# Kernel optimization log

Measured on AMD Instinct MI355X. Metric: run time of the kernel, lower is better.

## Reference

```python
"""Bidirectional hybrid encoder trunk (Hymba-style parallel head groups), DEPTH layers.

Each layer:
  h = RMSNorm(x)
  one combined input projection h @ w_in -> columns partitioned into
    group A: windowed GQA (8 q heads, 2 kv heads, dim 64, +/-128 window, learned per-head sink logit)
    group B: differential attention (4 heads, q/k halves of dim 64, values of dim 128, learned lambda)
  QK-norm (per-head RMSNorm) + rotary (theta 1e4, full head dim) on all q/k
  group outputs concatenated over heads -> one output projection -> residual add
  h = RMSNorm(x); ConvGLU channel mixer: up-proj -> centred depthwise conv (width 3) on gate branch
    -> SiLU(gate) * value -> down-proj -> residual add
Input  x: (BATCH, SEQ, D_MODEL) float32; per-layer parameters stacked on a leading DEPTH axis.
Output:   (BATCH, SEQ, D_MODEL).
"""
import math
import jax, jax.numpy as jnp
from jax import lax
import numpy as np

D_MODEL = 1024
BATCH = 8
SEQ = 2048
DEPTH = 2

HEAD_DIM = 64
SWA_Q_HEADS = 8
SWA_KV_HEADS = 2
WINDOW = 128
BLOCK = 128
DIFF_HEADS = 4
DIFF_QK_DIM = 64
DIFF_V_DIM = 2 * DIFF_QK_DIM
D_FF = ((8 * D_MODEL // 3 + 127) // 128) * 128
CONV_WIDTH = 3
ROPE_THETA = 10000.0
EPS = 1e-6
NEG = -1e30

SWA_Q = SWA_Q_HEADS * HEAD_DIM
SWA_KV = SWA_KV_HEADS * HEAD_DIM
DIFF_Q = DIFF_HEADS * 2 * DIFF_QK_DIM
DIFF_V = DIFF_HEADS * DIFF_V_DIM
IN_COLS = SWA_Q + 2 * SWA_KV + 2 * DIFF_Q + DIFF_V
MIX_WIDTH = SWA_Q + DIFF_V


def rmsnorm(x, g):
    xf = x.astype(jnp.float32)
    y = xf * lax.rsqrt(jnp.mean(xf * xf, axis=-1, keepdims=True) + EPS)
    return (y * g.astype(jnp.float32)).astype(x.dtype)


def rope_tables(seq, dim):
    inv = 1.0 / (ROPE_THETA ** (jnp.arange(0, dim, 2, dtype=jnp.float32) / dim))
    ang = jnp.arange(seq, dtype=jnp.float32)[:, None] * inv[None, :]
    return jnp.cos(ang), jnp.sin(ang)


def apply_rope(x, cos, sin):
    x1, x2 = jnp.split(x.astype(jnp.float32), 2, axis=-1)
    c = cos[None, :, None, :]
    s = sin[None, :, None, :]
    return jnp.concatenate([x1 * c - x2 * s, x2 * c + x1 * s], axis=-1).astype(x.dtype)


def windowed_gqa_sink(q, k, v, sink):
    B, S, Hq, D = q.shape
    Hkv = k.shape[2]
    G = Hq // Hkv
    nb = S // BLOCK
    qb = q.reshape(B, nb, BLOCK, Hkv, G, D)

    def band(t):
        tp = jnp.pad(t, ((0, 0), (BLOCK, BLOCK), (0, 0), (0, 0)))
        tb = tp.reshape(B, nb + 2, BLOCK, Hkv, D)
        return jnp.concatenate([tb[:, :-2], tb[:, 1:-1], tb[:, 2:]], axis=2)

    kb, vb = band(k), band(v)
    scores = jnp.einsum('bnqhgd,bnkhd->bnhgqk', qb, kb,
                        preferred_element_type=jnp.float32) * (D ** -0.5)
    qpos = jnp.arange(nb)[:, None] * BLOCK + jnp.arange(BLOCK)[None, :]
    kpos = (jnp.arange(nb)[:, None] - 1) * BLOCK + jnp.arange(3 * BLOCK)[None, :]
    rel = kpos[:, None, :] - qpos[:, :, None]
    valid = (jnp.abs(rel) <= WINDOW) & (kpos[:, None, :] >= 0) & (kpos[:, None, :] < S)
    scores = jnp.where(valid[None, :, None, None], scores, NEG)
    sink_l = sink.astype(jnp.float32).reshape(Hkv, G)[None, None, :, :, None, None]
    m = jnp.maximum(jnp.max(scores, axis=-1, keepdims=True), sink_l)
    p = jnp.exp(scores - m)
    p = p / (jnp.sum(p, axis=-1, keepdims=True) + jnp.exp(sink_l - m))
    out = jnp.einsum('bnhgqk,bnkhd->bnqhgd', p.astype(v.dtype), vb)
    return out.reshape(B, S, Hq, D)


def diff_attention(q, k, v, lam):
    B, S, H, _, Dk = q.shape
    nb = S // BLOCK
    qb = jnp.moveaxis(q.reshape(B, nb, BLOCK, H, 2, Dk), 1, 0)
    scale = Dk ** -0.5

    def one_block(qi):
        s = jnp.einsum('bqhcd,bkhcd->bhcqk', qi, k,
                       preferred_element_type=jnp.float32) * scale
        p = jax.nn.softmax(s, axis=-1)
        w = p[:, :, 0] - lam * p[:, :, 1]
        return jnp.einsum('bhqk,bkhd->bqhd', w.astype(v.dtype), v)

    out = lax.map(one_block, qb)
    return jnp.moveaxis(out, 0, 1).reshape(B, S, H, v.shape[-1])


def centred_dwconv(x, w, b):
    S = x.shape[1]
    half = CONV_WIDTH // 2
    xp = jnp.pad(x, ((0, 0), (half, half), (0, 0)))
    out = b
    for j in range(CONV_WIDTH):
        out = out + xp[:, j:j + S, :] * w[j]
    return out


def setup_inputs(seed: int = 0) -> dict:
    key = jax.random.key(seed)
    ks = jax.random.split(key, 20)
    f32 = jnp.float32
    nrm = lambda k, shp, sc: jax.random.normal(k, shp, f32) * sc
    L = DEPTH
    return {
        "x": nrm(ks[0], (BATCH, SEQ, D_MODEL), 1.0),
        "g_attn": 1.0 + nrm(ks[1], (L, D_MODEL), 0.02),
        "w_in": nrm(ks[2], (L, D_MODEL, IN_COLS), D_MODEL ** -0.5),
        "qn_a": 1.0 + nrm(ks[3], (L, HEAD_DIM), 0.02),
        "kn_a": 1.0 + nrm(ks[4], (L, HEAD_DIM), 0.02),
        "sink": nrm(ks[5], (L, SWA_Q_HEADS), 0.5),
        "qn_b": 1.0 + nrm(ks[6], (L, DIFF_QK_DIM), 0.02),
        "kn_b": 1.0 + nrm(ks[7], (L, DIFF_QK_DIM), 0.02),
        "lq1": nrm(ks[8], (L, DIFF_QK_DIM), 0.1),
        "lk1": nrm(ks[9], (L, DIFF_QK_DIM), 0.1),
        "lq2": nrm(ks[10], (L, DIFF_QK_DIM), 0.1),
        "lk2": nrm(ks[11], (L, DIFF_QK_DIM), 0.1),
        "subln": 1.0 + nrm(ks[12], (L, DIFF_V_DIM), 0.02),
        "w_out": nrm(ks[13], (L, MIX_WIDTH, D_MODEL), MIX_WIDTH ** -0.5),
        "g_ffn": 1.0 + nrm(ks[14], (L, D_MODEL), 0.02),
        "w_up": nrm(ks[15], (L, D_MODEL, 2 * D_FF), D_MODEL ** -0.5),
        "conv_w": nrm(ks[16], (L, CONV_WIDTH, D_FF), CONV_WIDTH ** -0.5),
        "conv_b": nrm(ks[17], (L, D_FF), 0.02),
        "w_down": nrm(ks[18], (L, D_FF, D_MODEL), D_FF ** -0.5),
    }


def reference(x, g_attn, w_in, qn_a, kn_a, sink, qn_b, kn_b, lq1, lk1, lq2, lk2,
              subln, w_out, g_ffn, w_up, conv_w, conv_b, w_down):
    B, S, _ = x.shape
    cos_a, sin_a = rope_tables(S, HEAD_DIM)
    cos_b, sin_b = rope_tables(S, DIFF_QK_DIM)
    offs = np.cumsum([SWA_Q, SWA_KV, SWA_KV, DIFF_Q, DIFF_Q]).tolist()
    for l in range(DEPTH):
        lambda_init = 0.8 - 0.6 * math.exp(-0.3 * l)
        h = rmsnorm(x, g_attn[l])
        proj = jnp.einsum('bsd,dc->bsc', h, w_in[l])
        qa, ka, va, qb, kb, vb = jnp.split(proj, offs, axis=-1)
        qa = apply_rope(rmsnorm(qa.reshape(B, S, SWA_Q_HEADS, HEAD_DIM), qn_a[l]), cos_a, sin_a)
        ka = apply_rope(rmsnorm(ka.reshape(B, S, SWA_KV_HEADS, HEAD_DIM), kn_a[l]), cos_a, sin_a)
        va = va.reshape(B, S, SWA_KV_HEADS, HEAD_DIM)
        ya = windowed_gqa_sink(qa, ka, va, sink[l])
        qb = apply_rope(rmsnorm(qb.reshape(B, S, 2 * DIFF_HEADS, DIFF_QK_DIM), qn_b[l]), cos_b, sin_b)
        kb = apply_rope(rmsnorm(kb.reshape(B, S, 2 * DIFF_HEADS, DIFF_QK_DIM), kn_b[l]), cos_b, sin_b)
        qb = qb.reshape(B, S, DIFF_HEADS, 2, DIFF_QK_DIM)
        kb = kb.reshape(B, S, DIFF_HEADS, 2, DIFF_QK_DIM)
        vb = vb.reshape(B, S, DIFF_HEADS, DIFF_V_DIM)
        lam = (jnp.exp(jnp.sum(lq1[l].astype(jnp.float32) * lk1[l].astype(jnp.float32)))
               - jnp.exp(jnp.sum(lq2[l].astype(jnp.float32) * lk2[l].astype(jnp.float32)))
               + lambda_init)
        yb = diff_attention(qb, kb, vb, lam)
        yb = rmsnorm(yb, subln[l]) * (1.0 - lambda_init)
        y = jnp.concatenate([ya.reshape(B, S, SWA_Q), yb.reshape(B, S, DIFF_V)], axis=-1)
        x = x + jnp.einsum('bsm,md->bsd', y, w_out[l])
        h = rmsnorm(x, g_ffn[l])
        gate, val = jnp.split(jnp.einsum('bsd,df->bsf', h, w_up[l]), 2, axis=-1)
        gate = centred_dwconv(gate, conv_w[l], conv_b[l])
        x = x + jnp.einsum('bsf,fd->bsd', jax.nn.silu(gate) * val, w_down[l])
    return x
```

## Files before the change

kernel.hip:

```cpp
#include <hip/hip_runtime.h>
#include <hip/hip_cooperative_groups.h>
#include <cstdio>
#include <cstdint>
namespace cg = cooperative_groups;
namespace pg8 {
#define PG8_LAS __attribute__((address_space(3)))
typedef unsigned short bf16_t;
typedef short bf16x8 __attribute__((ext_vector_type(8)));
typedef float f32x4 __attribute__((ext_vector_type(4)));
typedef unsigned u32x4 __attribute__((ext_vector_type(4)));
constexpr int BM = 256, BK = 64, HALF = 128, HTB = HALF * BK * 2  , STAGE_BYTES = 8 * HTB, NXCD = 8, WGM = 8;

__host__ __device__ __forceinline__ int lds_byte(int r, int c) { const int st = (r >> 4) * 2 + (c >> 5), rr = r & 15, cc = c & 31, ob = rr * 64 + cc * 2; return st * 1024 + (ob ^ (((ob >> 9) & 1) << 5)); }
__host__ __device__ __forceinline__ void stage_rc(int b, int& R, int& C) { const int st = b / 1024, sb = b % 1024, swz = sb ^ (((sb >> 9) & 1) << 5); R = (st >> 1) * 16 + swz / 64; C = (st & 1) * 32 + (swz % 64) / 2; }
__host__ __device__ __forceinline__ int perm32(int rho) { const int n = rho >> 4, i = rho & 15; return 8 * (i >> 2) + 4 * n + (i & 3); }

struct Unit { int pm, pn; };
struct Gemm { const bf16_t* A; const bf16_t* Bt; int M, N, K; };

struct StaticOrder {
    int nM, nN, nwg, G, c;
    __host__ __device__ void init(int M, int N, int G_, int c_) { nM = M / BM; nN = N / BM; nwg = nM * nN; G = G_; c = c_; }
    __host__ __device__ bool next(int i, Unit& u) const {
        const long L = (long)i * G + c; if (L >= nwg) return false;
        int wgid = (int)L; { const int q = nwg / NXCD, r = nwg % NXCD, xcd = wgid % NXCD, off = wgid / NXCD; wgid = (xcd < r ? xcd * (q + 1) : r * (q + 1) + (xcd - r) * q) + off; }
        const int nig = WGM * nN, gid = wgid / nig, fm = gid * WGM, gsz = (nM - fm) < WGM ? (nM - fm) : WGM;
        u.pm = fm + ((wgid % nig) % gsz); u.pn = (wgid % nig) / gsz; return true;
    }
    __device__ __forceinline__ void a_ready(const Unit&) const {}
    __device__ __forceinline__ void done(const Unit&) const {}
};

__device__ __forceinline__ unsigned cvt_pk_bf16(float lo, float hi) { unsigned r; asm volatile("v_cvt_pk_bf16_f32 %0, %1, %2" : "=v"(r) : "v"(lo), "v"(hi)); return r; }
template <class Epi, class Sched, bool ALIGN_EPI = false, bool SP2 = false>
__device__ __forceinline__ void gemm_phase(PG8_LAS unsigned char* lds, const Gemm g, const Sched& S, const Epi& E) {
    int tid = threadIdx.x; asm volatile("" : "+v"(tid)); const int wid = __builtin_amdgcn_readfirstlane(tid >> 6), lane = tid & 63, wr = wid >> 2, wc = wid & 3, fr = lane & 15, fq = lane >> 4;
    const int K = g.K, nt = K / BK;
    unsigned voffA[2], voffB[2];
#pragma unroll
    for (int i = 0; i < 2; ++i) { int R, C; stage_rc(tid * 16 + i * 8192, R, C); const int Rb = Epi::PERM ? ((R & ~31) + perm32(R & 31)) : R;
        voffA[i] = (unsigned)(R * K + C) * 2u; voffB[i] = (unsigned)(Rb * K + C) * 2u; }
    const size_t kstep = (size_t)(BK * 2);
    const size_t hstep = (size_t)HALF * K * 2;
    const size_t tstep = 2 * hstep;
    const unsigned ldsw = (unsigned)wid * 1024u;
    const int aoff = lds_byte(wr * 64 + fr, fq * 8), boff = lds_byte(wc * 32 + fr, fq * 8);
#define PG8_SA(b, h) (((b) * 2 + (h)) * HTB)
#define PG8_SB(b, h) ((4 + (b) * 2 + (h)) * HTB)
#define PG8_STAGE(bufoff, gbase, voff) do { _Pragma("unroll") for (int _i = 0; _i < 2; ++_i) \
        __builtin_amdgcn_global_load_lds((const unsigned*)((const char*)(gbase) + (voff)[_i]), (PG8_LAS unsigned*)(lds + (bufoff) + ldsw + _i * 8192), 16, 0, 0); } while (0)
#define PG8_LDA(dst, b, h) do { _Pragma("unroll") for (int m = 0; m < 4; ++m) _Pragma("unroll") for (int k = 0; k < 2; ++k) dst[m][k] = *(const PG8_LAS bf16x8*)(lds + PG8_SA(b, h) + aoff + m * 2048 + k * 1024); } while (0)
#define PG8_LDB(dst, b, h) do { _Pragma("unroll") for (int n = 0; n < 2; ++n) _Pragma("unroll") for (int k = 0; k < 2; ++k) dst[n][k] = *(const PG8_LAS bf16x8*)(lds + PG8_SB(b, h) + boff + n * 2048 + k * 1024); } while (0)
#define PG8_MMA(ai, bj, At, Bt) do { __builtin_amdgcn_s_setprio(1); _Pragma("unroll") for (int m = 0; m < 4; ++m) _Pragma("unroll") for (int n = 0; n < 2; ++n) _Pragma("unroll") for (int k = 0; k < 2; ++k) \
        acc[ai][bj][m][n] = __builtin_amdgcn_mfma_f32_16x16x32_bf16(Bt[n][k], At[m][k], acc[ai][bj][m][n], 0, 0, 0); __builtin_amdgcn_s_setprio(0); } while (0)
#define PG8_WAIT_V(n) asm volatile("s_waitcnt vmcnt(" #n ")" ::: "memory")
#define PG8_WAIT_L(n) asm volatile("s_waitcnt lgkmcnt(" #n ")" ::: "memory")
#define PG8_BAR __builtin_amdgcn_s_barrier()
#define PG8_SCHED __builtin_amdgcn_sched_barrier(0)
    Unit cur, nxt; int ui = 0;
    if (!S.next(0, cur)) return;
    f32x4 acc[2][2][4][2];
#pragma unroll
    for (int a = 0; a < 2; ++a)
#pragma unroll
        for (int b = 0; b < 2; ++b)
#pragma unroll
            for (int m = 0; m < 4; ++m)
#pragma unroll
                for (int n = 0; n < 2; ++n) acc[a][b][m][n] = (f32x4){0.f, 0.f, 0.f, 0.f};
    bf16x8 At[4][2], B0[2][2], B1[2][2];
    const char* cA = (const char*)g.A + (size_t)cur.pm * tstep; const char* cB = (const char*)g.Bt + (size_t)cur.pn * tstep;
    S.a_ready(cur);
    if constexpr (SP2) {
        PG8_STAGE(PG8_SB(0, 0), cB, voffB); PG8_STAGE(PG8_SB(0, 1), cB + hstep, voffB); PG8_STAGE(PG8_SA(0, 0), cA, voffA); PG8_STAGE(PG8_SA(0, 1), cA + hstep, voffA);
        if (wr == 1) PG8_BAR;
        PG8_WAIT_V(2); PG8_BAR;
        PG8_STAGE(PG8_SB(1, 0), cB + kstep, voffB); PG8_STAGE(PG8_SA(1, 0), cA + kstep, voffA); PG8_STAGE(PG8_SB(1, 1), cB + hstep + kstep, voffB);
        PG8_WAIT_V(6); PG8_BAR;
    } else {
        PG8_STAGE(PG8_SB(0, 0), cB, voffB); PG8_STAGE(PG8_SA(0, 0), cA, voffA); PG8_STAGE(PG8_SB(0, 1), cB + hstep, voffB); PG8_STAGE(PG8_SA(0, 1), cA + hstep, voffA);
        if (wr == 1) PG8_BAR;
        PG8_WAIT_V(4); PG8_BAR;
        PG8_STAGE(PG8_SB(1, 0), cB + kstep, voffB); PG8_STAGE(PG8_SA(1, 0), cA + kstep, voffA); PG8_STAGE(PG8_SB(1, 1), cB + hstep + kstep, voffB);
        PG8_WAIT_V(6); PG8_BAR;
    }
    for (;;) {
        const bool has_next = S.next(ui + 1, nxt);
        const char* nA = has_next ? (const char*)g.A + (size_t)nxt.pm * tstep : cA; const char* nB = has_next ? (const char*)g.Bt + (size_t)nxt.pn * tstep : cB;
        for (int t = 0; t < nt; t += 2) {
            const bool last = (t == nt - 2);
            const char* a1 = cA + (size_t)(t + 1) * kstep;
            const char* a2 = last ? nA : cA + (size_t)(t + 2) * kstep; const char* b2 = last ? nB : cB + (size_t)(t + 2) * kstep;
            const char* a3 = a2 + kstep; const char* b3 = b2 + kstep;
            if (last && has_next) S.a_ready(nxt);
            if constexpr (SP2) {
            PG8_LDB(B0, 0, 0); PG8_LDB(B1, 0, 1); PG8_SCHED; PG8_LDA(At, 0, 0); PG8_STAGE(PG8_SA(1, 1), a1 + hstep, voffA);
            PG8_WAIT_V(8); PG8_WAIT_L(0); PG8_BAR; PG8_MMA(0, 0, At, B0); PG8_MMA(0, 1, At, B1); PG8_BAR; PG8_SCHED;
            PG8_LDA(At, 0, 1); PG8_STAGE(PG8_SB(0, 0), b2, voffB); PG8_STAGE(PG8_SB(0, 1), b2 + hstep, voffB); PG8_STAGE(PG8_SA(0, 0), a2, voffA);
            PG8_WAIT_V(8); PG8_WAIT_L(0); PG8_BAR; PG8_MMA(1, 0, At, B0); PG8_MMA(1, 1, At, B1); PG8_BAR; PG8_SCHED;
            PG8_LDB(B0, 1, 0); PG8_LDB(B1, 1, 1); PG8_SCHED; PG8_LDA(At, 1, 0); PG8_STAGE(PG8_SA(0, 1), a2 + hstep, voffA);
            PG8_WAIT_V(8); PG8_WAIT_L(0); PG8_BAR; PG8_MMA(0, 0, At, B0); PG8_MMA(0, 1, At, B1); PG8_BAR; PG8_SCHED;
            PG8_LDA(At, 1, 1); PG8_STAGE(PG8_SB(1, 0), b3, voffB); PG8_STAGE(PG8_SB(1, 1), b3 + hstep, voffB); PG8_STAGE(PG8_SA(1, 0), a3, voffA);
            PG8_WAIT_V(8); PG8_WAIT_L(0); PG8_BAR; PG8_MMA(1, 0, At, B0); PG8_MMA(1, 1, At, B1); PG8_BAR; PG8_SCHED;
            } else {
            PG8_LDB(B0, 0, 0); PG8_SCHED; PG8_LDA(At, 0, 0); PG8_STAGE(PG8_SA(1, 1), a1 + hstep, voffA);
            PG8_WAIT_L(8); PG8_BAR; PG8_WAIT_L(0); PG8_MMA(0, 0, At, B0); PG8_BAR; PG8_SCHED;
            PG8_LDB(B1, 0, 1); PG8_STAGE(PG8_SB(0, 0), b2, voffB);
            PG8_BAR; PG8_WAIT_L(0); PG8_MMA(0, 1, At, B1); PG8_BAR;
            PG8_LDA(At, 0, 1); PG8_STAGE(PG8_SA(0, 0), a2, voffA);
            PG8_BAR; PG8_WAIT_L(0); PG8_MMA(1, 0, At, B0); PG8_BAR; PG8_SCHED;
            PG8_STAGE(PG8_SB(0, 1), b2 + hstep, voffB);
            PG8_WAIT_V(6); PG8_BAR; PG8_MMA(1, 1, At, B1); PG8_BAR;
            PG8_LDB(B0, 1, 0); PG8_SCHED; PG8_LDA(At, 1, 0); PG8_STAGE(PG8_SA(0, 1), a2 + hstep, voffA);
            PG8_WAIT_L(8); PG8_BAR; PG8_WAIT_L(0); PG8_MMA(0, 0, At, B0); PG8_BAR; PG8_SCHED;
            PG8_LDB(B1, 1, 1); PG8_STAGE(PG8_SB(1, 0), b3, voffB);
            PG8_BAR; PG8_WAIT_L(0); PG8_MMA(0, 1, At, B1); PG8_BAR;
            PG8_LDA(At, 1, 1); PG8_STAGE(PG8_SA(1, 0), a3, voffA);
            PG8_BAR; PG8_WAIT_L(0); PG8_MMA(1, 0, At, B0); PG8_BAR; PG8_SCHED;
            PG8_STAGE(PG8_SB(1, 1), b3 + hstep, voffB);
            PG8_WAIT_V(6); PG8_BAR; PG8_MMA(1, 1, At, B1); PG8_BAR;
            }
        }
        if constexpr (ALIGN_EPI) { if (wr == 0) PG8_BAR; }
        if constexpr (!Epi::AFTER_DRAIN) { E(acc, cur, wr, wc, fr, fq); S.done(cur); }
        if (!has_next) break;
#pragma unroll
        for (int a = 0; a < 2; ++a)
#pragma unroll
            for (int b = 0; b < 2; ++b)
#pragma unroll
                for (int m = 0; m < 4; ++m)
#pragma unroll
                    for (int n = 0; n < 2; ++n) acc[a][b][m][n] = (f32x4){0.f, 0.f, 0.f, 0.f};
        cur = nxt; cA = nA; cB = nB; ++ui;
        if constexpr (ALIGN_EPI) { if (wr == 1) PG8_BAR; }
    }
    PG8_WAIT_V(0);
    if constexpr (!ALIGN_EPI) { if (wr == 0) PG8_BAR; }
    PG8_BAR;
    if constexpr (Epi::AFTER_DRAIN) { E.fused(acc, cur, wr, wc, fr, fq, lds, wid, lane); S.done(cur); }
#undef PG8_SA
#undef PG8_SB
#undef PG8_STAGE
#undef PG8_LDA
#undef PG8_LDB
#undef PG8_MMA
#undef PG8_WAIT_V
#undef PG8_WAIT_L
#undef PG8_BAR
#undef PG8_SCHED
}
}
#define LAS __attribute__((address_space(3)))
typedef unsigned short bf16;
using pg8::f32x4; using pg8::u32x4; using pg8::Unit; using pg8::cvt_pk_bf16; using pg8::bf16x8;
typedef unsigned u32x2 __attribute__((ext_vector_type(2)));

constexpr int NB = 8, S = 2048, D = 1024, M = NB * S, NIN = 2304, FF = 2816, NUP = 2 * FF, DEPTH = 2;
constexpr float EPS = 1e-6f;
constexpr float LOG2E = 1.4426950408889634f;
constexpr float QSCALE = 0.125f * LOG2E;
constexpr int XL_OFF = 131072;
constexpr int LDS_BYTES = 131072 + 8192;

__device__ __forceinline__ float dot4(f32x4 a) { return (a[0] * a[0] + a[1] * a[1]) + (a[2] * a[2] + a[3] * a[3]); }
__device__ __forceinline__ float silu_f(float v) { return v * __builtin_amdgcn_rcpf(1.f + __expf(-v)); }

struct EpiInProj {
    static constexpr bool PERM = true, AFTER_DRAIN = false;
    bf16* O; const float* qn_a; const float* kn_a; const float* qn_b; const float* kn_b; const float* cosT; const float* sinT;
    __device__ __forceinline__ void operator()(const f32x4 (&acc)[2][2][4][2], const Unit& u, int wr, int wc, int fr, int fq) const {
        asm volatile("" : "+v"(fr), "+v"(fq));
        const int pn = u.pn;
        const float* g = nullptr; float sc = 1.f;
        if (pn < 2) { g = qn_a; sc = QSCALE; }
        else if (pn == 2) { if (wc < 2) g = kn_a; }
        else if (pn < 5) { g = qn_b; sc = QSCALE; }
        else if (pn < 7) { g = kn_b; }
        const int colb = pn * 256 + wc * 64 + 8 * fq;
        const int row0 = u.pm * 256 + wr * 64 + fr;
        if (g) {
            f32x4 g1[2], g2[2];
#pragma unroll
            for (int n = 0; n < 2; ++n) { g1[n] = *(const f32x4*)(g + 8 * fq + 4 * n); g2[n] = *(const f32x4*)(g + 32 + 8 * fq + 4 * n); }
#pragma unroll
            for (int ai = 0; ai < 2; ++ai)
#pragma unroll
                for (int m = 0; m < 4; ++m) {
                    const int row = row0 + ai * 128 + m * 16;
                    const f32x4 a0 = acc[ai][0][m][0], a1 = acc[ai][0][m][1], b0 = acc[ai][1][m][0], b1 = acc[ai][1][m][1];
                    float ss = (dot4(a0) + dot4(a1)) + (dot4(b0) + dot4(b1));
                    ss += __shfl_xor(ss, 16); ss += __shfl_xor(ss, 32);
                    const float rs = rsqrtf(ss * (1.f / 64.f) + EPS) * sc;
                    const size_t ro = (size_t)(row & (S - 1)) * 32 + 8 * fq;
                    const f32x4 c0 = *(const f32x4*)(cosT + ro), c1 = *(const f32x4*)(cosT + ro + 4), s0 = *(const f32x4*)(sinT + ro), s1 = *(const f32x4*)(sinT + ro + 4);
                    const f32x4 y10 = a0 * rs * g1[0], y11 = a1 * rs * g1[1], y20 = b0 * rs * g2[0], y21 = b1 * rs * g2[1];
                    const f32x4 o10 = y10 * c0 - y20 * s0, o11 = y11 * c1 - y21 * s1, o20 = y20 * c0 + y10 * s0, o21 = y21 * c1 + y11 * s1;
                    u32x4 w1, w2;
                    w1.x = cvt_pk_bf16(o10[0], o10[1]); w1.y = cvt_pk_bf16(o10[2], o10[3]); w1.z = cvt_pk_bf16(o11[0], o11[1]); w1.w = cvt_pk_bf16(o11[2], o11[3]);
                    w2.x = cvt_pk_bf16(o20[0], o20[1]); w2.y = cvt_pk_bf16(o20[2], o20[3]); w2.z = cvt_pk_bf16(o21[0], o21[1]); w2.w = cvt_pk_bf16(o21[2], o21[3]);
                    bf16* op = O + (size_t)row * NIN + colb;
                    *(u32x4*)op = w1; *(u32x4*)(op + 32) = w2;
                }
        } else {
#pragma unroll
            for (int ai = 0; ai < 2; ++ai)
#pragma unroll
                for (int m = 0; m < 4; ++m) {
                    const int row = row0 + ai * 128 + m * 16;
                    bf16* op = O + (size_t)row * NIN + colb;
#pragma unroll
                    for (int bj = 0; bj < 2; ++bj) { const f32x4 v0 = acc[ai][bj][m][0], v1 = acc[ai][bj][m][1]; u32x4 w;
                        w.x = cvt_pk_bf16(v0[0], v0[1]); w.y = cvt_pk_bf16(v0[2], v0[3]); w.z = cvt_pk_bf16(v1[0], v1[1]); w.w = cvt_pk_bf16(v1[2], v1[3]);
                        *(u32x4*)(op + 32 * bj) = w; }
                }
        }
    }
};

struct EpiResid {
    static constexpr bool PERM = true, AFTER_DRAIN = false;
    const float* base; float* out;
    __device__ __forceinline__ void operator()(const f32x4 (&acc)[2][2][4][2], const Unit& u, int wr, int wc, int fr, int fq) const {
        asm volatile("" : "+v"(fr), "+v"(fq));
        const int col0 = u.pn * 256 + wc * 32 + 8 * fq, row0 = u.pm * 256 + wr * 64 + fr;
#pragma unroll
        for (int ai = 0; ai < 2; ++ai)
#pragma unroll
            for (int m = 0; m < 4; ++m) {
                const size_t off = (size_t)(row0 + ai * 128 + m * 16) * D + col0;
#pragma unroll
                for (int bj = 0; bj < 2; ++bj) {
                    const f32x4 x0 = *(const f32x4*)(base + off + bj * 128), x1 = *(const f32x4*)(base + off + bj * 128 + 4);
                    *(f32x4*)(out + off + bj * 128) = x0 + acc[ai][bj][m][0]; *(f32x4*)(out + off + bj * 128 + 4) = x1 + acc[ai][bj][m][1];
                }
            }
    }
};

struct EpiUpConv {
    static constexpr bool PERM = true, AFTER_DRAIN = false;
    bf16* ACT; const float* cw; const float* cb; float* edge; float* part; LAS float* xl;
    __device__ __forceinline__ void operator()(const f32x4 (&acc)[2][2][4][2], const Unit& u, int wr, int wc, int fr, int fq) const {
        asm volatile("" : "+v"(fr), "+v"(fq));
        const int lane = 16 * fq + fr;
        const int cl0 = 32 * wc + 8 * fq, ch0 = 128 * u.pn + cl0;
#pragma unroll
        for (int ai = 0; ai < 2; ++ai) {
            const int chunk = 2 * ai + wr;
            if (fr == 0) { *(LAS f32x4*)(xl + (chunk * 2 + 0) * 128 + cl0) = acc[ai][0][0][0]; *(LAS f32x4*)(xl + (chunk * 2 + 0) * 128 + cl0 + 4) = acc[ai][0][0][1]; }
            if (fr == 15) { *(LAS f32x4*)(xl + (chunk * 2 + 1) * 128 + cl0) = acc[ai][0][3][0]; *(LAS f32x4*)(xl + (chunk * 2 + 1) * 128 + cl0 + 4) = acc[ai][0][3][1]; }
        }
        asm volatile("s_waitcnt lgkmcnt(0)" ::: "memory"); __builtin_amdgcn_s_barrier(); asm volatile("" ::: "memory");
        const int lup = (lane & ~15) | ((fr + 15) & 15), ldn = (lane & ~15) | ((fr + 1) & 15);
        const bool seq_first = (u.pm & 7) == 0, seq_last = (u.pm & 7) == 7;
#pragma unroll
        for (int ai = 0; ai < 2; ++ai) {
            const int chunk = 2 * ai + wr;
#pragma unroll
            for (int n = 0; n < 2; ++n) {
                const int ch = ch0 + 4 * n;
                const f32x4 w0 = *(const f32x4*)(cw + ch), w1 = *(const f32x4*)(cw + FF + ch), w2 = *(const f32x4*)(cw + 2 * FF + ch), bb = *(const f32x4*)(cb + ch);
                const f32x4 above = (chunk > 0) ? *(const LAS f32x4*)(xl + ((chunk - 1) * 2 + 1) * 128 + cl0 + 4 * n) : (f32x4){0.f, 0.f, 0.f, 0.f};
                const f32x4 below = (chunk < 3) ? *(const LAS f32x4*)(xl + ((chunk + 1) * 2 + 0) * 128 + cl0 + 4 * n) : (f32x4){0.f, 0.f, 0.f, 0.f};
                f32x4 Rprev = above, Lcur;
#pragma unroll
                for (int e = 0; e < 4; ++e) Lcur[e] = __shfl(acc[ai][0][0][n][e], ldn);
#pragma unroll
                for (int m = 0; m < 4; ++m) {
                    const int rt = ai * 128 + wr * 64 + m * 16 + fr;
                    const size_t row = (size_t)u.pm * 256 + rt;
                    const f32x4 cur = acc[ai][0][m][n], val = acc[ai][1][m][n];
                    f32x4 Rm, Lnext = below;
#pragma unroll
                    for (int e = 0; e < 4; ++e) { Rm[e] = __shfl(cur[e], lup); if (m < 3) Lnext[e] = __shfl(acc[ai][0][m < 3 ? m + 1 : 3][n][e], ldn); }
                    const f32x4 up = (fr == 0) ? Rprev : Rm, dn = (fr == 15) ? Lnext : Lcur;
                    Rprev = Rm; Lcur = Lnext;
                    const f32x4 pre = bb + w0 * up + w1 * cur + w2 * dn;
                    f32x4 res;
#pragma unroll
                    for (int e = 0; e < 4; ++e) res[e] = silu_f(pre[e]) * val[e];
                    if (rt == 0) {
                        *(f32x4*)(edge + ((size_t)u.pm * 2 + 0) * FF + ch) = cur;
                        if (!seq_first) { float* pp = part + (((size_t)u.pm * 2 + 0) * FF + ch) * 2;
                            *(f32x4*)pp = (f32x4){pre[0], val[0], pre[1], val[1]}; *(f32x4*)(pp + 4) = (f32x4){pre[2], val[2], pre[3], val[3]}; }
                    }
                    if (rt == 255) {
                        *(f32x4*)(edge + ((size_t)u.pm * 2 + 1) * FF + ch) = cur;
                        if (!seq_last) { float* pp = part + (((size_t)u.pm * 2 + 1) * FF + ch) * 2;
                            *(f32x4*)pp = (f32x4){pre[0], val[0], pre[1], val[1]}; *(f32x4*)(pp + 4) = (f32x4){pre[2], val[2], pre[3], val[3]}; }
                    }
                    u32x2 w; w.x = cvt_pk_bf16(res[0], res[1]); w.y = cvt_pk_bf16(res[2], res[3]);
                    *(u32x2*)(ACT + row * FF + ch) = w;
                }
            }
        }
    }
};
namespace att {
typedef __attribute__((ext_vector_type(16))) float f32x16;
typedef __attribute__((ext_vector_type(4))) short s16x4;
typedef short v4i16_t __attribute__((ext_vector_type(4)));
typedef LAS const char* lptr;
__device__ __forceinline__ s16x4 vtr(lptr p) { return __builtin_bit_cast(s16x4, __builtin_amdgcn_ds_read_tr16_b64_v4i16((LAS v4i16_t*)p)); }
__device__ __forceinline__ bf16x8 pack8(const f32x16& s, int b) {
    u32x4 w; w.x = cvt_pk_bf16(s[b], s[b + 1]); w.y = cvt_pk_bf16(s[b + 2], s[b + 3]); w.z = cvt_pk_bf16(s[b + 4], s[b + 5]); w.w = cvt_pk_bf16(s[b + 6], s[b + 7]);
    return __builtin_bit_cast(bf16x8, w);
}
#define MFMA32(a, b, c) __builtin_amdgcn_mfma_f32_32x32x16_bf16((a), (b), (c), 0, 0, 0)
constexpr int KROW = 144, VROWD = 320, VROWA = 192;
constexpr int DSTG = 2 * 64 * KROW + 64 * VROWD;
constexpr int ASTG = 64 * KROW + 64 * VROWA;

__device__ __forceinline__ void diff_unit(LAS char* lds, const bf16* __restrict__ QKV, bf16* __restrict__ Y, int b, int h, int qb, float Mb, float lam, const float* __restrict__ subln, float outscale) {
    int tid = threadIdx.x; asm volatile("" : "+v"(tid)); const int lane = tid & 63, w = __builtin_amdgcn_readfirstlane(tid >> 6), q = lane & 31, hi = lane >> 5;
    const int rg = w >> 1, c = w & 1;
    const size_t rowQ = (size_t)b * S + qb * 128 + rg * 32 + q;
    const bf16* qp = QKV + rowQ * NIN + 768 + (2 * h + c) * 64 + hi * 8;
    bf16x8 qf[4];
#pragma unroll
    for (int ds = 0; ds < 4; ++ds) qf[ds] = *(const bf16x8*)(qp + ds * 16);
    const int lrow = tid >> 4, lcc = tid & 15;
    const bf16* kg = QKV + ((size_t)b * S + lrow) * NIN + 1280 + 128 * h + lcc * 8;
    const bf16* vg = QKV + ((size_t)b * S + lrow) * NIN + 1792 + 128 * h + lcc * 8;
    const int kdst = (lcc >> 3) * (64 * KROW) + lrow * KROW + (lcc & 7) * 16;
    const int vdst = 2 * 64 * KROW + lrow * VROWD + lcc * 16;
    u32x4 st0, st1, st2, st3;
#define DLOAD(t) do { const size_t o_ = (size_t)(t) * 64 * NIN; st0 = *(const u32x4*)(kg + o_); st1 = *(const u32x4*)(kg + o_ + 32 * NIN); st2 = *(const u32x4*)(vg + o_); st3 = *(const u32x4*)(vg + o_ + 32 * NIN); } while (0)
#define DSTORE(bo) do { *(LAS u32x4*)(lds + (bo) + kdst) = st0; *(LAS u32x4*)(lds + (bo) + kdst + 32 * KROW) = st1; *(LAS u32x4*)(lds + (bo) + vdst) = st2; *(LAS u32x4*)(lds + (bo) + vdst + 32 * VROWD) = st3; } while (0)
    f32x16 o[4];
#pragma unroll
    for (int i = 0; i < 4; ++i) o[i] = (f32x16){0.f};
    float l = 0.f;
    DLOAD(0); DSTORE(0); __syncthreads();
    const int koff = c * (64 * KROW) + q * KROW + hi * 16;
    const int voff = 2 * 64 * KROW + (4 * hi + ((lane & 15) >> 2)) * VROWD + ((lane >> 4) & 1) * 32 + (lane & 3) * 8;
    for (int t = 0; t < S / 64; ++t) {
        const int cur = (t & 1) * DSTG, nxt = DSTG - cur;
        if (t + 1 < S / 64) DLOAD(t + 1);
        lptr kb = (lptr)(lds + cur + koff);
        f32x16 s0 = (f32x16){0.f}, s1 = (f32x16){0.f};
#pragma unroll
        for (int ds = 0; ds < 4; ++ds) {
            const bf16x8 k0 = *(const LAS bf16x8*)(kb + ds * 32), k1 = *(const LAS bf16x8*)(kb + 32 * KROW + ds * 32);
            s0 = MFMA32(k0, qf[ds], s0); s1 = MFMA32(k1, qf[ds], s1);
        }
        float ls = 0.f;
#pragma unroll
        for (int r = 0; r < 16; ++r) { s0[r] = __builtin_amdgcn_exp2f(s0[r] - Mb); s1[r] = __builtin_amdgcn_exp2f(s1[r] - Mb); ls += s0[r] + s1[r]; }
        l += ls;
        bf16x8 pf[4]; pf[0] = pack8(s0, 0); pf[1] = pack8(s0, 8); pf[2] = pack8(s1, 0); pf[3] = pack8(s1, 8);
        lptr vb = (lptr)(lds + cur + voff);
#pragma unroll
        for (int ks = 0; ks < 4; ++ks)
#pragma unroll
            for (int db = 0; db < 4; ++db) {
                const s16x4 lo = vtr(vb + ks * 16 * VROWD + db * 64), hh = vtr(vb + ks * 16 * VROWD + 8 * VROWD + db * 64);
                const bf16x8 vf = (bf16x8){lo[0], lo[1], lo[2], lo[3], hh[0], hh[1], hh[2], hh[3]};
                o[db] = MFMA32(vf, pf[ks], o[db]);
            }
        if (t + 1 < S / 64) DSTORE(nxt);
        __syncthreads();
    }
#undef DLOAD
#undef DSTORE
    l += __shfl_xor(l, 32);
    const float inv = 1.f / l;
    LAS f32x4* xb = (LAS f32x4*)lds + rg * (16 * 64) + lane;
    if (c == 1) {
#pragma unroll
        for (int db = 0; db < 4; ++db)
#pragma unroll
            for (int r4 = 0; r4 < 4; ++r4) xb[(db * 4 + r4) * 64] = (f32x4){o[db][4 * r4], o[db][4 * r4 + 1], o[db][4 * r4 + 2], o[db][4 * r4 + 3]} * inv;
    }
    __syncthreads();
    if (c == 0) {
        float ss = 0.f;
#pragma unroll
        for (int db = 0; db < 4; ++db)
#pragma unroll
            for (int r4 = 0; r4 < 4; ++r4) { const f32x4 ot = xb[(db * 4 + r4) * 64];
#pragma unroll
                for (int e = 0; e < 4; ++e) { const float d = o[db][4 * r4 + e] * inv - lam * ot[e]; o[db][4 * r4 + e] = d; ss += d * d; } }
        ss += __shfl_xor(ss, 32);
        const float rs = rsqrtf(ss * (1.f / 128.f) + EPS) * outscale;
        bf16* yp = Y + rowQ * D + 512 + 128 * h + 4 * hi;
#pragma unroll
        for (int db = 0; db < 4; ++db)
#pragma unroll
            for (int r4 = 0; r4 < 4; ++r4) { const f32x4 gw = *(const f32x4*)(subln + 32 * db + 8 * r4 + 4 * hi);
                u32x2 wv; wv.x = cvt_pk_bf16(o[db][4 * r4] * rs * gw[0], o[db][4 * r4 + 1] * rs * gw[1]); wv.y = cvt_pk_bf16(o[db][4 * r4 + 2] * rs * gw[2], o[db][4 * r4 + 3] * rs * gw[3]);
                *(u32x2*)(yp + 32 * db + 8 * r4) = wv; }
    }
    __syncthreads();
}

__device__ __forceinline__ void swa_unit(LAS char* lds, const bf16* __restrict__ QKV, bf16* __restrict__ Y, int b, int kvh, int n, float Mb, const float* __restrict__ sink) {
    int tid = threadIdx.x; asm volatile("" : "+v"(tid)); const int lane = tid & 63, w = __builtin_amdgcn_readfirstlane(tid >> 6), q = lane & 31, hi = lane >> 5;
    const int head = kvh * 4 + (w >> 1), rb = (w & 1) * 64;
    const size_t rowQ = (size_t)b * S + n * 128 + rb + q;
    bf16x8 qf[2][4];
#pragma unroll
    for (int rg = 0; rg < 2; ++rg)
#pragma unroll
        for (int ds = 0; ds < 4; ++ds) qf[rg][ds] = *(const bf16x8*)(QKV + (rowQ + 32 * rg) * NIN + head * 64 + hi * 8 + ds * 16);
    const int lrow = tid >> 3, lcc = tid & 7;
    const long kp0 = (long)b * S + (long)(n - 1) * 128 + lrow;
    const bf16* kg = QKV + kp0 * NIN + 512 + kvh * 64 + lcc * 8;
    const bf16* vg = QKV + kp0 * NIN + 640 + kvh * 64 + lcc * 8;
    const int kdst = lrow * KROW + lcc * 16, vdst = 64 * KROW + lrow * VROWA + lcc * 16;
    u32x4 st0, st1;
#define ALOAD(t) do { const long o_ = (long)(t) * 64 * NIN; st0 = *(const u32x4*)(kg + o_); st1 = *(const u32x4*)(vg + o_); } while (0)
#define ASTORE(bo) do { *(LAS u32x4*)(lds + (bo) + kdst) = st0; *(LAS u32x4*)(lds + (bo) + vdst) = st1; } while (0)
    f32x16 o[2][2];
#pragma unroll
    for (int i = 0; i < 2; ++i)
#pragma unroll
        for (int j = 0; j < 2; ++j) o[i][j] = (f32x16){0.f};
    float l[2] = {0.f, 0.f};
    const int t0 = (n == 0) ? 2 : 0, t1 = (n == S / 128 - 1) ? 4 : 6;
    ALOAD(t0); ASTORE((t0 & 1) * ASTG); __syncthreads();
    const int koff = q * KROW + hi * 16;
    const int voff = 64 * KROW + (4 * hi + ((lane & 15) >> 2)) * VROWA + ((lane >> 4) & 1) * 32 + (lane & 3) * 8;
    for (int t = t0; t < t1; ++t) {
        const int cur = (t & 1) * ASTG, nxt = ASTG - cur;
        if (t + 1 < t1) ALOAD(t + 1);
        lptr kb = (lptr)(lds + cur + koff);
        lptr vb = (lptr)(lds + cur + voff);
#pragma unroll
        for (int rg = 0; rg < 2; ++rg) {
            const int i0 = rb + 32 * rg;
            if (64 * t + 63 >= i0 && 64 * t <= i0 + 31 + 256) {
                f32x16 s0 = (f32x16){0.f}, s1 = (f32x16){0.f};
#pragma unroll
                for (int ds = 0; ds < 4; ++ds) {
                    const bf16x8 k0 = *(const LAS bf16x8*)(kb + ds * 32), k1 = *(const LAS bf16x8*)(kb + 32 * KROW + ds * 32);
                    s0 = MFMA32(k0, qf[rg][ds], s0); s1 = MFMA32(k1, qf[rg][ds], s1);
                }
                const int jb = 64 * t + 4 * hi - (i0 + q);
                float ls = 0.f;
#pragma unroll
                for (int r = 0; r < 16; ++r) {
                    const int d0 = jb + (r & 3) + 8 * (r >> 2), d1 = d0 + 32;
                    const float p0 = __builtin_amdgcn_exp2f(s0[r] - Mb), p1 = __builtin_amdgcn_exp2f(s1[r] - Mb);
                    s0[r] = ((unsigned)d0 <= 256u) ? p0 : 0.f; s1[r] = ((unsigned)d1 <= 256u) ? p1 : 0.f; ls += s0[r] + s1[r];
                }
                l[rg] += ls;
                bf16x8 pf[4]; pf[0] = pack8(s0, 0); pf[1] = pack8(s0, 8); pf[2] = pack8(s1, 0); pf[3] = pack8(s1, 8);
#pragma unroll
                for (int ks = 0; ks < 4; ++ks)
#pragma unroll
                    for (int db = 0; db < 2; ++db) {
                        const s16x4 lo = vtr(vb + ks * 16 * VROWA + db * 64), hh = vtr(vb + ks * 16 * VROWA + 8 * VROWA + db * 64);
                        const bf16x8 vf = (bf16x8){lo[0], lo[1], lo[2], lo[3], hh[0], hh[1], hh[2], hh[3]};
                        o[rg][db] = MFMA32(vf, pf[ks], o[rg][db]);
                    }
            }
        }
        if (t + 1 < t1) ASTORE(nxt);
        __syncthreads();
    }
#undef ALOAD
#undef ASTORE
    const float sk = __builtin_amdgcn_exp2f(sink[head] * LOG2E - Mb);
#pragma unroll
    for (int rg = 0; rg < 2; ++rg) {
        float lt = l[rg]; lt += __shfl_xor(lt, 32);
        const float inv = 1.f / (lt + sk);
        bf16* yp = Y + (rowQ + 32 * rg) * D + head * 64 + 4 * hi;
#pragma unroll
        for (int db = 0; db < 2; ++db)
#pragma unroll
            for (int r4 = 0; r4 < 4; ++r4) { u32x2 wv; wv.x = cvt_pk_bf16(o[rg][db][4 * r4] * inv, o[rg][db][4 * r4 + 1] * inv); wv.y = cvt_pk_bf16(o[rg][db][4 * r4 + 2] * inv, o[rg][db][4 * r4 + 3] * inv);
                *(u32x2*)(yp + 32 * db + 8 * r4) = wv; }
    }
}
}
constexpr size_t MiB = 1u << 20;
constexpr size_t WS_CTL = 0, CTL_BYTES = 65536;
constexpr int MISC_OFF = 131072 + 4096;
constexpr size_t WS_ROPE = 1 * MiB;
constexpr size_t WS_W = 2 * MiB, W_LAYER = 23 * MiB;
constexpr size_t W_IN = 0, W_OUT = (size_t)NIN * D * 2, W_UP = W_OUT + (size_t)D * D * 2, W_DOWN = W_UP + (size_t)NUP * D * 2;
static_assert(W_DOWN + (size_t)D * FF * 2 <= W_LAYER, "weights");
constexpr size_t WS_H = 48 * MiB;
constexpr size_t WS_QKV = 80 * MiB;
constexpr size_t WS_Y = 152 * MiB;
constexpr size_t WS_ACT = 80 * MiB;
constexpr size_t WS_EDGE = 184 * MiB;
constexpr size_t WS_PART = 186 * MiB;
constexpr size_t WS_END = 190 * MiB;
static_assert(WS_ACT + (size_t)M * FF * 2 <= WS_EDGE && WS_QKV + (size_t)M * NIN * 2 <= WS_Y && WS_Y + (size_t)M * D * 2 <= WS_EDGE, "ws map");

#ifndef REP_P0
#define REP_P0 1
#endif
#ifndef REP_P1
#define REP_P1 1
#endif
#ifndef REP_P3B
#define REP_P3B 1
#endif
#ifndef REP_P4
#define REP_P4 1
#endif
#ifndef ATT_REP
#define ATT_REP 1
#endif
#ifndef REP_P5
#define REP_P5 1
#endif
#ifndef REP_P3
#define REP_P3 1
#endif
#ifndef REP_SYNC
#define REP_SYNC 1
#endif
struct Args {
    const float *x, *g_attn, *w_in, *qn_a, *kn_a, *sink, *qn_b, *kn_b, *lq1, *lk1, *lq2, *lk2, *subln, *w_out, *g_ffn, *w_up, *conv_w, *conv_b, *w_down;
    float* out; unsigned char* ws;
    int rep[8];
};

__device__ __forceinline__ float wave_sum(float v) {
#pragma unroll
    for (int o = 1; o < 64; o <<= 1) v += __shfl_xor(v, o);
    return v;
}
__device__ __forceinline__ float wave_max(float v) {
#pragma unroll
    for (int o = 1; o < 64; o <<= 1) v = fmaxf(v, __shfl_xor(v, o));
    return v;
}
__device__ __forceinline__ unsigned f2bf(float f) { unsigned u = __builtin_bit_cast(unsigned, f); return (u + 0x7fffu + ((u >> 16) & 1u)) >> 16; }
__device__ __forceinline__ unsigned pk2(float lo, float hi) { return f2bf(lo) | (f2bf(hi) << 16); }

__device__ __forceinline__ void transpose_item(const float* __restrict__ W, int K, int N, bf16* __restrict__ WT, LAS float* scr, int kb, int nb, int dnb, int lane) {
    const int k0 = 64 * kb, n0 = 32 * nb;
#pragma unroll 8
    for (int i = 0; i < 32; ++i) { const int kk = 2 * i + (lane >> 5); scr[kk * 33 + (lane & 31)] = W[(size_t)(k0 + kk) * N + n0 + (lane & 31)]; }
    asm volatile("s_waitcnt lgkmcnt(0)" ::: "memory");
    const int c = lane & 7;
#pragma unroll
    for (int j = 0; j < 4; ++j) { const int n = (lane >> 3) + 8 * j; const LAS float* s = scr + (8 * c) * 33 + n;
        u32x4 o; o.x = pk2(s[0 * 33], s[1 * 33]); o.y = pk2(s[2 * 33], s[3 * 33]); o.z = pk2(s[4 * 33], s[5 * 33]); o.w = pk2(s[6 * 33], s[7 * 33]);
        *(u32x4*)(WT + (size_t)(32 * dnb + n) * K + k0 + 8 * c) = o; }
    asm volatile("s_waitcnt lgkmcnt(0)" ::: "memory");
}

__device__ __forceinline__ void rms_rows(const float* x, const float* __restrict__ g, bf16* __restrict__ out, int gw, int ngw, int lane) {
    f32x4 gv[4];
#pragma unroll
    for (int j = 0; j < 4; ++j) gv[j] = *(const f32x4*)(g + 4 * lane + 256 * j);
    for (int m = gw; m < M; m += ngw) {
        const f32x4* xr = (const f32x4*)(x + (size_t)m * D) + lane; f32x4 v[4]; float s = 0.f;
#pragma unroll
        for (int j = 0; j < 4; ++j) { v[j] = xr[64 * j]; s += dot4(v[j]); }
        const float rs = rsqrtf(wave_sum(s) * (1.f / D) + EPS);
        u32x2* o8 = (u32x2*)(out + (size_t)m * D) + lane;
#pragma unroll
        for (int j = 0; j < 4; ++j) { const f32x4 y = v[j] * rs * gv[j]; u32x2 wv; wv.x = pk2(y[0], y[1]); wv.y = pk2(y[2], y[3]); o8[64 * j] = wv; }
    }
}

#define XB_TMO      128
#define XB_XCNT(j)  (256  + 64 * (j))
#define XB_XSUB(j)  (1280 + 64 * (j))
#define XB_XGEN(j)  (2304 + 64 * (j))
#define XB_TOP      3328
#define XB_TOPGEN   3392
#define XCD_BAR_WORDS 3456
#define XB_SPIN_CAP (1u << 18)

__device__ __forceinline__ unsigned xb_ld(unsigned* p)              { return __hip_atomic_load(p, __ATOMIC_RELAXED, __HIP_MEMORY_SCOPE_AGENT); }
__device__ __forceinline__ unsigned xb_add(unsigned* p, unsigned v) { return __hip_atomic_fetch_add(p, v, __ATOMIC_RELAXED, __HIP_MEMORY_SCOPE_AGENT); }
__device__ __forceinline__ unsigned xb_xcc_id() { return (unsigned)__builtin_amdgcn_s_getreg((3 << 11) | 20) & 0xFu; }
#define XB_SPIN(cond, bar) do { unsigned _sp = 0; while (cond) { __builtin_amdgcn_s_sleep(1); \
    if ((++_sp & 255u) == 0u) { if (xb_ld(&(bar)[XB_TMO])) break; if (_sp > XB_SPIN_CAP) { atomicAdd(&(bar)[XB_TMO], 1u); break; } } } } while (0)

struct XcdBarrier {
    unsigned* bar; unsigned x;
    volatile LAS unsigned* st;
};

__device__ __forceinline__ XcdBarrier xcd_barrier_post(unsigned* bar, volatile LAS unsigned* st) {
    XcdBarrier b; b.bar = bar; b.x = xb_xcc_id(); b.st = st;
    if (threadIdx.x == 0) (void)xb_add(&bar[XB_XCNT(b.x)], 1u);
    return b;
}
__device__ __forceinline__ void xcd_barrier_complete(unsigned* bar, unsigned x, unsigned& nloc, unsigned& nx) {
    const unsigned G = gridDim.x * gridDim.y * gridDim.z;
    unsigned sum, cnt, mine, sp = 0u;
    for (;;) {
        sum = 0u; cnt = 0u; mine = 0u;
#pragma unroll
        for (unsigned j = 0; j < 16; ++j) { const unsigned c = xb_ld(&bar[XB_XCNT(j)]); sum += c; cnt += (c > 0u) ? 1u : 0u; mine = (j == x) ? c : mine; }
        if (sum == G) break;
        __builtin_amdgcn_s_sleep(1);
        if ((++sp & 255u) == 0u) { if (xb_ld(&bar[XB_TMO])) break; if (sp > XB_SPIN_CAP) { atomicAdd(&bar[XB_TMO], 1u); break; } }
    }
    nloc = mine > 0u ? mine : 1u; nx = cnt > 0u ? cnt : 1u;
}

__device__ __forceinline__ void xcd_barrier(const XcdBarrier& b) {
    asm volatile("s_waitcnt vmcnt(0)" ::: "memory");
    __syncthreads();
    if (threadIdx.x == 0) {
        unsigned* bar = b.bar;
        __builtin_amdgcn_s_waitcnt(0);
        unsigned nloc = b.st[0], nx = b.st[1];
        if (nloc == 0u) { xcd_barrier_complete(bar, b.x, nloc, nx); b.st[0] = nloc; b.st[1] = nx; }
        const unsigned old = xb_add(&bar[XB_XSUB(b.x)], 1u);
        const unsigned gen = old / nloc;
        if (old + 1u == (gen + 1u) * nloc) {
            __builtin_amdgcn_fence(__ATOMIC_RELEASE, "agent");
            asm volatile("s_waitcnt vmcnt(0)" ::: "memory");
            const unsigned og = xb_add(&bar[XB_TOP], 1u);
            const unsigned tg = og / nx;
            if (og + 1u == (tg + 1u) * nx) xb_add(&bar[XB_TOPGEN], 1u);
            else XB_SPIN(xb_ld(&bar[XB_TOPGEN]) == tg, bar);
            __builtin_amdgcn_fence(__ATOMIC_ACQUIRE, "agent");
            xb_add(&bar[XB_XGEN(b.x)], 1u);
            asm volatile("s_waitcnt vmcnt(0)" ::: "memory");
        } else {
            XB_SPIN(xb_ld(&bar[XB_XGEN(b.x)]) == gen, bar);
            __builtin_amdgcn_fence(__ATOMIC_ACQUIRE, "agent");
            asm volatile("s_waitcnt vmcnt(0)" ::: "memory");
        }
    }
    __syncthreads();
}

__global__ void __launch_bounds__(512, 2) mega_fwd(Args a) {
    extern __shared__ __attribute__((aligned(16))) unsigned char lds_raw[];
    LAS unsigned char* lds = (LAS unsigned char*)lds_raw;
    cg::grid_group grid = cg::this_grid();
    const int tid = threadIdx.x, lane = tid & 63, wave = __builtin_amdgcn_readfirstlane(tid >> 6);
    const int G = gridDim.x, bx = blockIdx.x;
    const int vcu = (G % 8 == 0) ? (bx % 8) * (G / 8) + bx / 8 : bx;
    const int gw = vcu * 8 + wave, ngw = G * 8;
    unsigned char* ws = a.ws;
    float* cosT = (float*)(ws + WS_ROPE); float* sinT = cosT + S * 32;
    bf16* Hb = (bf16*)(ws + WS_H); bf16* QKV = (bf16*)(ws + WS_QKV); bf16* Yb = (bf16*)(ws + WS_Y); bf16* ACT = (bf16*)(ws + WS_ACT);
    float* edge = (float*)(ws + WS_EDGE); float* part = (float*)(ws + WS_PART);
    volatile LAS unsigned* misc = (volatile LAS unsigned*)(lds + MISC_OFF);
    if (tid < 16) misc[tid] = 0u;
    __syncthreads();
    const XcdBarrier xbar = xcd_barrier_post((unsigned*)(ws + WS_CTL) + 1024, misc);
    grid.sync();

    for (int rep0 = 0; rep0 < a.rep[0]; ++rep0) {
        LAS float* scr = (LAS float*)(lds + wave * 16384);
        constexpr int I_IN = 16 * 72, I_OUT = 16 * 32, I_UP = 16 * 176, I_DOWN = 44 * 32, I_L = I_IN + I_OUT + I_UP + I_DOWN;
        for (int it = gw; it < DEPTH * I_L; it += ngw) {
            const int l = it / I_L; int r = it % I_L;
            unsigned char* wl = ws + WS_W + (size_t)l * W_LAYER;
            if (r < I_IN) { const int kb = r / 72, nb = r % 72; const int pn = nb >> 3, wc = (nb >> 1) & 3, bj = nb & 1;
                transpose_item(a.w_in + (size_t)l * D * NIN, D, NIN, (bf16*)(wl + W_IN), scr, kb, nb, 8 * pn + 4 * bj + wc, lane); continue; }
            r -= I_IN;
            if (r < I_OUT) { const int kb = r / 32, nb = r % 32; transpose_item(a.w_out + (size_t)l * D * D, D, D, (bf16*)(wl + W_OUT), scr, kb, nb, nb, lane); continue; }
            r -= I_OUT;
            if (r < I_UP) { const int kb = r / 176, nb = r % 176; const int isv = nb >= 88, nn = isv ? nb - 88 : nb; const int dnb = 8 * (nn >> 2) + 4 * isv + (nn & 3);
                transpose_item(a.w_up + (size_t)l * D * NUP, D, NUP, (bf16*)(wl + W_UP), scr, kb, nb, dnb, lane); continue; }
            r -= I_UP;
            { const int kb = r / 32, nb = r % 32; transpose_item(a.w_down + (size_t)l * FF * D, FF, D, (bf16*)(wl + W_DOWN), scr, kb, nb, nb, lane); }
        }
        for (int i = vcu * 512 + tid; i < S * 32; i += G * 512) {
            const int pos = i >> 5, j = i & 31;
// ... 123 lines not shown
```

Before: 1.347 ms.

## Triple-buffer diff-attention K/V via direct global-to-LDS loads with swizzled layout

```diff
diff --git a/kernel.hip b/kernel.hip
--- a/kernel.hip
+++ b/kernel.hip
@@ -225,16 +225,19 @@
         asm volatile("" : "+v"(fr), "+v"(fq));
         const int col0 = u.pn * 256 + wc * 32 + 8 * fq, row0 = u.pm * 256 + wr * 64 + fr;
 #pragma unroll
-        for (int ai = 0; ai < 2; ++ai)
-#pragma unroll
-            for (int m = 0; m < 4; ++m) {
-                const size_t off = (size_t)(row0 + ai * 128 + m * 16) * D + col0;
-#pragma unroll
-                for (int bj = 0; bj < 2; ++bj) {
-                    const f32x4 x0 = *(const f32x4*)(base + off + bj * 128), x1 = *(const f32x4*)(base + off + bj * 128 + 4);
-                    *(f32x4*)(out + off + bj * 128) = x0 + acc[ai][bj][m][0]; *(f32x4*)(out + off + bj * 128 + 4) = x1 + acc[ai][bj][m][1];
-                }
-            }
+        for (int ai = 0; ai < 2; ++ai) {
+            f32x4 x[4][2][2];
+#pragma unroll
+            for (int m = 0; m < 4; ++m) { const size_t off = (size_t)(row0 + ai * 128 + m * 16) * D + col0;
+#pragma unroll
+                for (int bj = 0; bj < 2; ++bj) { x[m][bj][0] = *(const f32x4*)(base + off + bj * 128); x[m][bj][1] = *(const f32x4*)(base + off + bj * 128 + 4); } }
+            asm volatile("" ::: "memory");
+#pragma unroll
+            for (int m = 0; m < 4; ++m) { const size_t off = (size_t)(row0 + ai * 128 + m * 16) * D + col0;
+#pragma unroll
+                for (int bj = 0; bj < 2; ++bj) { *(f32x4*)(out + off + bj * 128) = x[m][bj][0] + acc[ai][bj][m][0]; *(f32x4*)(out + off + bj * 128 + 4) = x[m][bj][1] + acc[ai][bj][m][1]; } }
+            asm volatile("" ::: "memory");
+        }
     }
 };
 
@@ -308,10 +311,17 @@
     return __builtin_bit_cast(bf16x8, w);
 }
 #define MFMA32(a, b, c) __builtin_amdgcn_mfma_f32_32x32x16_bf16((a), (b), (c), 0, 0, 0)
+
+#define LGKM_WAIT(n) asm volatile("s_waitcnt lgkmcnt(" #n ")" ::: "memory")
+#define SCHED_FENCE() __builtin_amdgcn_sched_barrier(0)
+__device__ __forceinline__ bf16x8 rd128(unsigned addr, int off) { bf16x8 r; asm volatile("ds_read_b128 %0, %1 offset:%c2" : "=&v"(r) : "v"(addr), "i"(off) : "memory"); return r; }
+__device__ __forceinline__ s16x4 rdtr(unsigned addr, int off) { s16x4 r; asm volatile("ds_read_b64_tr_b16 %0, %1 offset:%c2" : "=&v"(r) : "v"(addr), "i"(off) : "memory"); return r; }
+#define VFRAG(lo, hh) ((bf16x8){lo[0], lo[1], lo[2], lo[3], hh[0], hh[1], hh[2], hh[3]})
 constexpr int KROW = 144, VROWD = 320, VROWA = 192;
 constexpr int DSTG = 2 * 64 * KROW + 64 * VROWD;
 constexpr int ASTG = 64 * KROW + 64 * VROWA;
 
+constexpr int DST3 = 32768;
 __device__ __forceinline__ void diff_unit(LAS char* lds, const bf16* __restrict__ QKV, bf16* __restrict__ Y, int b, int h, int qb, float Mb, float lam, const float* __restrict__ subln, float outscale) {
     int tid = threadIdx.x; asm volatile("" : "+v"(tid)); const int lane = tid & 63, w = __builtin_amdgcn_readfirstlane(tid >> 6), q = lane & 31, hi = lane >> 5;
     const int rg = w >> 1, c = w & 1;
@@ -320,50 +330,71 @@
     bf16x8 qf[4];
 #pragma unroll
     for (int ds = 0; ds < 4; ++ds) qf[ds] = *(const bf16x8*)(qp + ds * 16);
-    const int lrow = tid >> 4, lcc = tid & 15;
-    const bf16* kg = QKV + ((size_t)b * S + lrow) * NIN + 1280 + 128 * h + lcc * 8;
-    const bf16* vg = QKV + ((size_t)b * S + lrow) * NIN + 1792 + 128 * h + lcc * 8;
-    const int kdst = (lcc >> 3) * (64 * KROW) + lrow * KROW + (lcc & 7) * 16;
-    const int vdst = 2 * 64 * KROW + lrow * VROWD + lcc * 16;
-    u32x4 st0, st1, st2, st3;
-#define DLOAD(t) do { const size_t o_ = (size_t)(t) * 64 * NIN; st0 = *(const u32x4*)(kg + o_); st1 = *(const u32x4*)(kg + o_ + 32 * NIN); st2 = *(const u32x4*)(vg + o_); st3 = *(const u32x4*)(vg + o_ + 32 * NIN); } while (0)
-#define DSTORE(bo) do { *(LAS u32x4*)(lds + (bo) + kdst) = st0; *(LAS u32x4*)(lds + (bo) + kdst + 32 * KROW) = st1; *(LAS u32x4*)(lds + (bo) + vdst) = st2; *(LAS u32x4*)(lds + (bo) + vdst + 32 * VROWD) = st3; } while (0)
+    const int krow = 8 * w + (lane >> 3), kch = (lane & 7) ^ ((krow >> 1) & 7);
+    const int vrow = 4 * w + (lane >> 4), vch = (lane & 15) ^ ((vrow & 3) << 2);
+    const bf16* kg = QKV + ((size_t)b * S + krow) * NIN + 1280 + 128 * h + kch * 8;
+    const bf16* vg = QKV + ((size_t)b * S + vrow) * NIN + 1792 + 128 * h + vch * 8;
+#define DDMA(t, so) do { const size_t o_ = (size_t)(t) * 64 * NIN; LAS unsigned char* d_ = (LAS unsigned char*)lds + (so) + w * 1024; \
+        __builtin_amdgcn_global_load_lds((const unsigned*)(kg + o_), (LAS unsigned*)(d_), 16, 0, 0); \
+        __builtin_amdgcn_global_load_lds((const unsigned*)(kg + o_ + 64), (LAS unsigned*)(d_ + 8192), 16, 0, 0); \
+        __builtin_amdgcn_global_load_lds((const unsigned*)(vg + o_), (LAS unsigned*)(d_ + 16384), 16, 0, 0); \
+        __builtin_amdgcn_global_load_lds((const unsigned*)(vg + o_ + 32 * NIN), (LAS unsigned*)(d_ + 16384 + 8192), 16, 0, 0); } while (0)
     f32x16 o[4];
 #pragma unroll
     for (int i = 0; i < 4; ++i) o[i] = (f32x16){0.f};
     float l = 0.f;
-    DLOAD(0); DSTORE(0); __syncthreads();
-    const int koff = c * (64 * KROW) + q * KROW + hi * 16;
-    const int voff = 2 * 64 * KROW + (4 * hi + ((lane & 15) >> 2)) * VROWD + ((lane >> 4) & 1) * 32 + (lane & 3) * 8;
-    for (int t = 0; t < S / 64; ++t) {
-        const int cur = (t & 1) * DSTG, nxt = DSTG - cur;
-        if (t + 1 < S / 64) DLOAD(t + 1);
-        lptr kb = (lptr)(lds + cur + koff);
-        f32x16 s0 = (f32x16){0.f}, s1 = (f32x16){0.f};
-#pragma unroll
-        for (int ds = 0; ds < 4; ++ds) {
-            const bf16x8 k0 = *(const LAS bf16x8*)(kb + ds * 32), k1 = *(const LAS bf16x8*)(kb + 32 * KROW + ds * 32);
-            s0 = MFMA32(k0, qf[ds], s0); s1 = MFMA32(k1, qf[ds], s1);
-        }
+    constexpr int NT = S / 64;
+    DDMA(0, 0); DDMA(1, DST3);
+    const unsigned lbase = (unsigned)(size_t)lds;
+    unsigned kofs[4], vofs[4];
+    { const int sw = (q >> 1) & 7, vq = (lane & 15) >> 2;
+#pragma unroll
+      for (int ds = 0; ds < 4; ++ds) kofs[ds] = (unsigned)(c * 8192 + q * 128 + (((2 * ds + hi) ^ sw) << 4));
+#pragma unroll
+      for (int db = 0; db < 4; ++db) vofs[db] = (unsigned)(16384 + (4 * hi + vq) * 256 + ((db ^ vq) << 6) + ((lane >> 4) & 1) * 32 + (lane & 3) * 8); }
+    f32x16 negm;
+#pragma unroll
+    for (int r = 0; r < 16; ++r) negm[r] = -Mb;
+    int so_cur = 0, so_nxt2 = 2 * DST3;
+    for (int t = 0; t < NT; ++t) {
+        asm volatile("s_waitcnt vmcnt(4)" ::: "memory");
+        __builtin_amdgcn_s_barrier();
+        asm volatile("" ::: "memory");
+        { const int tn = (t + 2 < NT) ? t + 2 : NT - 1; DDMA(tn, so_nxt2); }
+        const unsigned sb = lbase + so_cur;
+        bf16x8 kf[8];
+#pragma unroll
+        for (int ds = 0; ds < 4; ++ds) { kf[2 * ds] = rd128(sb + kofs[ds], 0); kf[2 * ds + 1] = rd128(sb + kofs[ds], 32 * 128); }
+        s16x4 vl[2][4], vh[2][4];
+#pragma unroll
+        for (int db = 0; db < 4; ++db) { vl[0][db] = rdtr(sb + vofs[db], 0); vh[0][db] = rdtr(sb + vofs[db], 8 * 256); }
+        LGKM_WAIT(8); SCHED_FENCE();
+        f32x16 s0 = negm, s1 = negm;
+#pragma unroll
+        for (int ds = 0; ds < 4; ++ds) { s0 = MFMA32(kf[2 * ds], qf[ds], s0); s1 = MFMA32(kf[2 * ds + 1], qf[ds], s1); }
         float ls = 0.f;
 #pragma unroll
-        for (int r = 0; r < 16; ++r) { s0[r] = __builtin_amdgcn_exp2f(s0[r] - Mb); s1[r] = __builtin_amdgcn_exp2f(s1[r] - Mb); ls += s0[r] + s1[r]; }
+        for (int r = 0; r < 16; ++r) { s0[r] = __builtin_amdgcn_exp2f(s0[r]); s1[r] = __builtin_amdgcn_exp2f(s1[r]); ls += s0[r] + s1[r]; }
         l += ls;
         bf16x8 pf[4]; pf[0] = pack8(s0, 0); pf[1] = pack8(s0, 8); pf[2] = pack8(s1, 0); pf[3] = pack8(s1, 8);
-        lptr vb = (lptr)(lds + cur + voff);
-#pragma unroll
-        for (int ks = 0; ks < 4; ++ks)
-#pragma unroll
-            for (int db = 0; db < 4; ++db) {
-                const s16x4 lo = vtr(vb + ks * 16 * VROWD + db * 64), hh = vtr(vb + ks * 16 * VROWD + 8 * VROWD + db * 64);
-                const bf16x8 vf = (bf16x8){lo[0], lo[1], lo[2], lo[3], hh[0], hh[1], hh[2], hh[3]};
-                o[db] = MFMA32(vf, pf[ks], o[db]);
-            }
-        if (t + 1 < S / 64) DSTORE(nxt);
-        __syncthreads();
-    }
-#undef DLOAD
-#undef DSTORE
+        SCHED_FENCE();
+#pragma unroll
+        for (int ks = 0; ks < 4; ++ks) {
+            if (ks < 3) {
+#pragma unroll
+                for (int db = 0; db < 4; ++db) { vl[(ks + 1) & 1][db] = rdtr(sb + vofs[db], (ks + 1) * 16 * 256); vh[(ks + 1) & 1][db] = rdtr(sb + vofs[db], (ks + 1) * 16 * 256 + 8 * 256); }
+                LGKM_WAIT(8);
+            } else { LGKM_WAIT(0); }
+            SCHED_FENCE();
+#pragma unroll
+            for (int db = 0; db < 4; ++db) o[db] = MFMA32(VFRAG(vl[ks & 1][db], vh[ks & 1][db]), pf[ks], o[db]);
+            SCHED_FENCE();
+        }
+        so_cur = (so_cur == 2 * DST3) ? 0 : so_cur + DST3; so_nxt2 = (so_nxt2 == 2 * DST3) ? 0 : so_nxt2 + DST3;
+    }
+#undef DDMA
+    asm volatile("s_waitcnt vmcnt(0)" ::: "memory");
+    __syncthreads();
     l += __shfl_xor(l, 32);
     const float inv = 1.f / l;
     LAS f32x4* xb = (LAS f32x4*)lds + rg * (16 * 64) + lane;
```

Measured after the change: 1.314 ms. 1.03x faster.
